# Optimization experiments

Measured on AMD Instinct MI355X. Metric: run time of the kernel, lower is better.

Reference implementation:

```python
"""Hybrid YOCO-style decoder trunk: forgetting-attention (FoX) layers, then multi-head latent attention (MLA) layers that all read ONE shared compressed K/V.

Each layer (post-norm, DeepNorm residual scaling):
  x <- LN(alpha*x + 0.5*SwiGLU_1(x))        first macaron half-step FFN
  x <- LN(alpha*x + Mixer(x))                FoX (first DEPTH//2 layers) or MLA (rest)
  x <- LN(alpha*x + 0.5*SwiGLU_2(x))        second macaron half-step FFN
  x <- LN(alpha*x + sigmoid(x Wg + bg) * (p[i] Wp))   per-layer input embedding
The MLA latent c_kv, decoupled rotary key k_rope and up-projected K_nope / V are computed
once from the residual stream leaving the last FoX layer and reused by every MLA layer.

Inputs:  x (BATCH, SEQ, D_MODEL) float32, p (DEPTH, BATCH, SEQ, PLE_DIM) float32, weights.
Output:  (BATCH, SEQ, D_MODEL).
"""
import jax, jax.numpy as jnp
from jax import lax

D_MODEL = 1024
BATCH = 8
SEQ = 4096
DEPTH = 2

N_A = DEPTH // 2
N_B = DEPTH - N_A
PLE_DIM = 256
FOX_HEADS = 16
FOX_HEAD_DIM = D_MODEL // FOX_HEADS
FOX_IN = 3 * D_MODEL + FOX_HEADS
FOX_GATE_BIAS = 3.0
MLA_HEADS = 16
QK_NOPE_DIM = 128
QK_ROPE_DIM = 64
V_HEAD_DIM = 128
Q_LORA_RANK = 384
KV_LORA_RANK = 256
ROPE_THETA = 10000.0
D_FF = 2816
BLOCK_Q = 128
LN_EPS = 1e-5
RMS_EPS = 1e-6
ALPHA = (2 * DEPTH) ** 0.25
BETA = (8 * DEPTH) ** -0.25


def layer_norm(x, g, b):
    xf = x.astype(jnp.float32)
    mu = jnp.mean(xf, axis=-1, keepdims=True)
    xc = xf - mu
    var = jnp.mean(xc * xc, axis=-1, keepdims=True)
    y = xc * lax.rsqrt(var + LN_EPS) * g.astype(jnp.float32) + b.astype(jnp.float32)
    return y.astype(x.dtype)


def rms_norm(x, g):
    xf = x.astype(jnp.float32)
    y = xf * lax.rsqrt(jnp.mean(xf * xf, axis=-1, keepdims=True) + RMS_EPS) * g.astype(jnp.float32)
    return y.astype(x.dtype)


def post_norm(x, delta, g, b):
    return layer_norm(ALPHA * x + delta, g, b)


def swiglu(x, w_in, w_out):
    h = x @ w_in
    gate, up = h[..., :D_FF], h[..., D_FF:]
    return (jax.nn.silu(gate) * up) @ w_out


def rope_tables(seq_len):
    half = QK_ROPE_DIM // 2
    inv = ROPE_THETA ** (-jnp.arange(half, dtype=jnp.float32) * (2.0 / QK_ROPE_DIM))
    ang = jnp.arange(seq_len, dtype=jnp.float32)[:, None] * inv[None, :]
    return jnp.cos(ang), jnp.sin(ang)


def rope(x, cos, sin):
    half = x.shape[-1] // 2
    xf = x.astype(jnp.float32)
    x1, x2 = xf[..., :half], xf[..., half:]
    return jnp.concatenate([x1 * cos - x2 * sin, x2 * cos + x1 * sin], axis=-1).astype(x.dtype)


def causal_block_attention(score_fn, v):
    '''Causal softmax attention swept over 128-query blocks.
    score_fn(start) -> float32 logits [B,H,BLOCK_Q,S] for queries start..start+BLOCK_Q-1.
    v: [B,S,H,Dv]. Returns [B,S,H,Dv].'''
    B, S, H, Dv = v.shape
    n_blocks = S // BLOCK_Q
    k_pos = jnp.arange(S)

    def one_block(blk):
        start = blk * BLOCK_Q
        s = score_fn(start)
        q_pos = start + jnp.arange(BLOCK_Q)
        s = jnp.where(k_pos[None, :] <= q_pos[:, None], s, -jnp.inf)
        w = jax.nn.softmax(s, axis=-1).astype(v.dtype)
        return jnp.einsum('bhqk,bkhd->bqhd', w, v)

    o = lax.map(one_block, jnp.arange(n_blocks))
    return jnp.moveaxis(o, 0, 1).reshape(B, S, H, Dv)


def fox_mixer(x, w_in, b_f, w_o):
    '''Forgetting attention: logit[t,s] = q_t.k_s/sqrt(d) + sum_{s<j<=t} log f_j, no positional encoding.'''
    B, S, _ = x.shape
    h = x @ w_in
    q = h[..., :D_MODEL].reshape(B, S, FOX_HEADS, FOX_HEAD_DIM)
    k = h[..., D_MODEL:2 * D_MODEL].reshape(B, S, FOX_HEADS, FOX_HEAD_DIM)
    v = h[..., 2 * D_MODEL:3 * D_MODEL].reshape(B, S, FOX_HEADS, FOX_HEAD_DIM)
    f_logit = h[..., 3 * D_MODEL:].astype(jnp.float32) + b_f.astype(jnp.float32)
    cum = jnp.cumsum(jax.nn.log_sigmoid(f_logit), axis=1).transpose(0, 2, 1)
    scale = FOX_HEAD_DIM ** -0.5

    def scores(start):
        qb = lax.dynamic_slice_in_dim(q, start, BLOCK_Q, axis=1)
        cb = lax.dynamic_slice_in_dim(cum, start, BLOCK_Q, axis=2)
        s = jnp.einsum('bqhd,bkhd->bhqk', qb, k).astype(jnp.float32) * scale
        return s + cb[:, :, :, None] - cum[:, :, None, :]

    o = causal_block_attention(scores, v)
    return o.reshape(B, S, D_MODEL) @ w_o


def shared_kv(x, w_down, kv_norm, w_up, cos, sin):
    '''MLA key/value side, computed once from the stream after the last FoX layer.'''
    B, S, _ = x.shape
    h = x @ w_down
    c_kv = rms_norm(h[..., :KV_LORA_RANK], kv_norm)
    k_rope = rope(h[..., KV_LORA_RANK:], cos, sin)
    kv = jnp.einsum('bsc,chd->bshd', c_kv, w_up)
    return kv[..., :QK_NOPE_DIM], k_rope, kv[..., QK_NOPE_DIM:]


def mla_mixer(x, w_dq, q_norm, w_uq, w_o, k_nope, k_rope, v, cos, sin):
    B, S, _ = x.shape
    c_q = rms_norm(x @ w_dq, q_norm)
    q = jnp.einsum('bsc,chd->bshd', c_q, w_uq)
    q_nope = q[..., :QK_NOPE_DIM]
    q_rope = rope(q[..., QK_NOPE_DIM:], cos[:, None, :], sin[:, None, :])
    scale = (QK_NOPE_DIM + QK_ROPE_DIM) ** -0.5

    def scores(start):
        qn = lax.dynamic_slice_in_dim(q_nope, start, BLOCK_Q, axis=1)
        qr = lax.dynamic_slice_in_dim(q_rope, start, BLOCK_Q, axis=1)
        s = jnp.einsum('bqhd,bkhd->bhqk', qn, k_nope) + jnp.einsum('bqhr,bkr->bhqk', qr, k_rope)
        return s.astype(jnp.float32) * scale

    o = causal_block_attention(scores, v)
    return o.reshape(B, S, MLA_HEADS * V_HEAD_DIM) @ w_o


def setup_inputs(seed: int = 0) -> dict:
    key = jax.random.key(seed)
    ks = iter(jax.random.split(key, 32))
    f32 = jnp.float32

    def nrm(shape, fan_in, scale=1.0):
        return jax.random.normal(next(ks), shape, f32) * (scale * fan_in ** -0.5)

    def gain(shape):
        return 1.0 + 0.02 * jax.random.normal(next(ks), shape, f32)

    def small(shape, s=0.02):
        return s * jax.random.normal(next(ks), shape, f32)

    x = jax.random.normal(next(ks), (BATCH, SEQ, D_MODEL), f32)
    p = jax.random.normal(next(ks), (DEPTH, BATCH, SEQ, PLE_DIM), f32)
    ffn1_w_in = nrm((DEPTH, D_MODEL, 2 * D_FF), D_MODEL)
    ffn1_w_out = nrm((DEPTH, D_FF, D_MODEL), D_FF, BETA)
    ffn2_w_in = nrm((DEPTH, D_MODEL, 2 * D_FF), D_MODEL)
    ffn2_w_out = nrm((DEPTH, D_FF, D_MODEL), D_FF, BETA)
    ln_g = gain((DEPTH, 4, D_MODEL))
    ln_b = small((DEPTH, 4, D_MODEL))
    ple_w_gate = nrm((DEPTH, D_MODEL, D_MODEL), D_MODEL)
    ple_b_gate = small((DEPTH, D_MODEL))
    ple_w_proj = nrm((DEPTH, PLE_DIM, D_MODEL), PLE_DIM, BETA)
    fox_w_in = nrm((N_A, D_MODEL, FOX_IN), D_MODEL)
    fox_w_in = fox_w_in.at[:, :, 2 * D_MODEL:3 * D_MODEL].multiply(BETA)
    fox_b_f = FOX_GATE_BIAS + 0.5 * jax.random.normal(next(ks), (N_A, FOX_HEADS), f32)
    fox_w_o = nrm((N_A, D_MODEL, D_MODEL), D_MODEL, BETA)
    mla_w_dq = nrm((N_B, D_MODEL, Q_LORA_RANK), D_MODEL)
    mla_q_norm = gain((N_B, Q_LORA_RANK))
    mla_w_uq = nrm((N_B, Q_LORA_RANK, MLA_HEADS, QK_NOPE_DIM + QK_ROPE_DIM), Q_LORA_RANK)
    mla_w_o = nrm((N_B, MLA_HEADS * V_HEAD_DIM, D_MODEL), MLA_HEADS * V_HEAD_DIM, BETA)
    kv_w_down = nrm((D_MODEL, KV_LORA_RANK + QK_ROPE_DIM), D_MODEL)
    kv_norm = gain((KV_LORA_RANK,))
    kv_w_up = nrm((KV_LORA_RANK, MLA_HEADS, QK_NOPE_DIM + V_HEAD_DIM), KV_LORA_RANK)
    kv_w_up = kv_w_up.at[:, :, QK_NOPE_DIM:].multiply(BETA)
    return {'x': x, 'p': p,
            'ffn1_w_in': ffn1_w_in, 'ffn1_w_out': ffn1_w_out,
            'ffn2_w_in': ffn2_w_in, 'ffn2_w_out': ffn2_w_out,
            'ln_g': ln_g, 'ln_b': ln_b,
            'ple_w_gate': ple_w_gate, 'ple_b_gate': ple_b_gate, 'ple_w_proj': ple_w_proj,
            'fox_w_in': fox_w_in, 'fox_b_f': fox_b_f, 'fox_w_o': fox_w_o,
            'mla_w_dq': mla_w_dq, 'mla_q_norm': mla_q_norm, 'mla_w_uq': mla_w_uq, 'mla_w_o': mla_w_o,
            'kv_w_down': kv_w_down, 'kv_norm': kv_norm, 'kv_w_up': kv_w_up}


def reference(x, p, ffn1_w_in, ffn1_w_out, ffn2_w_in, ffn2_w_out, ln_g, ln_b,
              ple_w_gate, ple_b_gate, ple_w_proj, fox_w_in, fox_b_f, fox_w_o,
              mla_w_dq, mla_q_norm, mla_w_uq, mla_w_o, kv_w_down, kv_norm, kv_w_up):
    S = x.shape[1]
    cos, sin = rope_tables(S)
    k_nope = k_rope = v_shared = None
    for i in range(DEPTH):
        if i == N_A:
            k_nope, k_rope, v_shared = shared_kv(x, kv_w_down, kv_norm, kv_w_up, cos, sin)
        x = post_norm(x, 0.5 * swiglu(x, ffn1_w_in[i], ffn1_w_out[i]), ln_g[i, 0], ln_b[i, 0])
        if i < N_A:
            mix = fox_mixer(x, fox_w_in[i], fox_b_f[i], fox_w_o[i])
        else:
            j = i - N_A
            mix = mla_mixer(x, mla_w_dq[j], mla_q_norm[j], mla_w_uq[j], mla_w_o[j],
                            k_nope, k_rope, v_shared, cos, sin)
        x = post_norm(x, mix, ln_g[i, 1], ln_b[i, 1])
        x = post_norm(x, 0.5 * swiglu(x, ffn2_w_in[i], ffn2_w_out[i]), ln_g[i, 2], ln_b[i, 2])
        gate = jax.nn.sigmoid((x @ ple_w_gate[i] + ple_b_gate[i]).astype(jnp.float32)).astype(x.dtype)
        x = post_norm(x, gate * (p[i] @ ple_w_proj[i]), ln_g[i, 3], ln_b[i, 3])
    return x
```

## Files before the change

### kernel.hip

```cpp
#include <hip/hip_runtime.h>
#include <hip/hip_cooperative_groups.h>
#include <cstdio>
#include <cstdint>
#include <cmath>
namespace cg = cooperative_groups;
#ifndef MULTI_LAUNCH
#define MULTI_LAUNCH 0
#endif
namespace pg8 {
#define PG8_LAS __attribute__((address_space(3)))
typedef unsigned short bf16_t;
typedef short bf16x8 __attribute__((ext_vector_type(8)));
typedef float f32x4 __attribute__((ext_vector_type(4)));
typedef unsigned u32x4 __attribute__((ext_vector_type(4)));
constexpr int BM = 256, BK = 64, HALF = 128, HTB = HALF * BK * 2  , STAGE_BYTES = 8 * HTB, NXCD = 8, WGM = 8;

__host__ __device__ __forceinline__ int lds_byte(int r, int c) { const int st = (r >> 4) * 2 + (c >> 5), rr = r & 15, cc = c & 31, ob = rr * 64 + cc * 2; return st * 1024 + (ob ^ (((ob >> 9) & 1) << 5)); }
__host__ __device__ __forceinline__ void stage_rc(int b, int& R, int& C) { const int st = b / 1024, sb = b % 1024, swz = sb ^ (((sb >> 9) & 1) << 5); R = (st >> 1) * 16 + swz / 64; C = (st & 1) * 32 + (swz % 64) / 2; }
__host__ __device__ __forceinline__ int perm32(int rho) { const int n = rho >> 4, i = rho & 15; return 8 * (i >> 2) + 4 * n + (i & 3); }

struct Unit { int pm, pn; };
struct Gemm { const bf16_t* A; const bf16_t* Bt; int M, N, K; };

struct StaticOrder {
// ... 283 lines not shown
                    for (int n = 0; n < 2; ++n) acc[a][b][m][n] = (f32x4){0.f, 0.f, 0.f, 0.f};
        cur = nxt; cA = nA; cB = nB; ++ui;
        if constexpr (ALIGN_EPI) { if (wr == 1) PG8_BAR; }
    }
    PG8_WAIT_V(0);
    if constexpr (!ALIGN_EPI) { if (wr == 0) PG8_BAR; }
    PG8_BAR;
    if constexpr (Epi::AFTER_DRAIN) { E.fused(acc, cur, wr, wc, fr, fq, lds, wid, lane); S.done(cur); }
#undef PG8_SA
#undef PG8_SB
#undef PG8_STAGE
#undef PG8_LDA
#undef PG8_LDB
#undef PG8_MMA
#undef PG8_WAIT_V
#undef PG8_WAIT_L
#undef PG8_BAR
#undef PG8_SCHED
}
}
namespace att {
#define ALAS __attribute__((address_space(3)))
typedef unsigned short bf16_t;
typedef short bf16x8 __attribute__((ext_vector_type(8)));
typedef short s16x4 __attribute__((ext_vector_type(4)));
typedef float f32x16 __attribute__((ext_vector_type(16)));
typedef float f32x4 __attribute__((ext_vector_type(4)));
typedef unsigned u32x4 __attribute__((ext_vector_type(4)));
typedef unsigned u32x2 __attribute__((ext_vector_type(2)));
typedef float f32x2_t __attribute__((ext_vector_type(2))); typedef __bf16 bf16x2_t __attribute__((ext_vector_type(2)));
__device__ __forceinline__ unsigned cvtpk(float lo, float hi) { f32x2_t v = {lo, hi}; bf16x2_t b = __builtin_convertvector(v, bf16x2_t); return __builtin_bit_cast(unsigned, b); }
__device__ __forceinline__ s16x4 vtr(const ALAS unsigned char* p) { return __builtin_bit_cast(s16x4, __builtin_amdgcn_ds_read_tr16_b64_v4i16((ALAS s16x4*)p)); }

template <int DQK, int DN, int DV, bool BIAS>
__device__ __forceinline__ void attn_unit(ALAS unsigned char* lds, const unsigned char* wsb, unsigned qoff, int qp, unsigned knoff, int knp, unsigned kroff, int krp,
                                          unsigned voff, int vp, unsigned ooff, int op, const float* nb, int q0) {
    constexpr int KP = DQK * 2 + 16, KBUF = 64 * KP, VBUF = 64 * DV * 2, OFF_V = 2 * KBUF, OFF_B = OFF_V + 2 * VBUF;
    constexpr int NKN = DN / 64, NKR = (DQK - DN) / 64, NVC = DV / 64, NST = DQK / 16, NDB = DV / 32;
    int tid_ = threadIdx.x; asm volatile("" : "+v"(tid_));
    const int tid = tid_, lane = tid & 63, r32 = lane & 31, hi = lane >> 5; const int wid = __builtin_amdgcn_readfirstlane(tid >> 6);
    const int NT = (q0 + 256) / 64;
    const int qrow = q0 + 32 * wid + r32, qmin = q0 + 32 * wid, qmax = qmin + 31;
    const int skey = tid >> 3, sc = tid & 7;
    const unsigned lkn = (unsigned)(skey * knp * 2 + sc * 16), lkr = (unsigned)(skey * krp * 2 + sc * 16), lv = (unsigned)(skey * vp * 2 + sc * 16);
    const unsigned tkn = 64u * (unsigned)knp * 2u, tkr = 64u * (unsigned)krp * 2u, tv = 64u * (unsigned)vp * 2u;
    u32x4 kreg[NKN + NKR], vreg[NVC]; f32x4 breg = (f32x4){0.f, 0.f, 0.f, 0.f};
#define ATT_LOADK(t) do { \
    _Pragma("unroll") for (int i_ = 0; i_ < NKN; ++i_) kreg[i_] = *(const u32x4*)(wsb + (size_t)(knoff + (unsigned)(t) * tkn + lkn) + i_ * 128); \
    _Pragma("unroll") for (int i_ = 0; i_ < NKR; ++i_) kreg[NKN + i_] = *(const u32x4*)(wsb + (size_t)(kroff + (unsigned)(t) * tkr + lkr) + i_ * 128); \
    if (BIAS) { if (tid < 16) breg = *(const f32x4*)(nb + 64 * (t) + 4 * tid); } } while (0)
#define ATT_LOADV(t) do { \
    _Pragma("unroll") for (int i_ = 0; i_ < NVC; ++i_) vreg[i_] = *(const u32x4*)(wsb + (size_t)(voff + (unsigned)(t) * tv + lv) + i_ * 128); } while (0)
#define ATT_STORE(buf) do { \
    _Pragma("unroll") for (int i_ = 0; i_ < NKN + NKR; ++i_) *(ALAS u32x4*)(lds + (buf) * KBUF + skey * KP + sc * 16 + i_ * 128) = kreg[i_]; \
    _Pragma("unroll") for (int i_ = 0; i_ < NVC; ++i_) *(ALAS u32x4*)(lds + OFF_V + (buf) * VBUF + (2 * i_ + (sc >> 2)) * 4096 + skey * 64 + (sc & 3) * 16) = vreg[i_]; \
    if (BIAS) { if (tid < 16) *(ALAS f32x4*)(lds + OFF_B + (buf) * 256 + tid * 16) = breg; } } while (0)
    ATT_LOADK(0); ATT_LOADV(0);
    bf16x8 qr[NST];
#pragma unroll
    for (int st = 0; st < NST; ++st) qr[st] = *(const bf16x8*)(wsb + (size_t)(qoff + (unsigned)(qrow * qp * 2 + 16 * hi)) + 32 * st);
    f32x16 o[NDB];
#pragma unroll
    for (int db = 0; db < NDB; ++db)
#pragma unroll
        for (int r = 0; r < 16; ++r) o[db][r] = 0.f;
    float mrun = -INFINITY, lrun = 0.f;
    ATT_STORE(0);
    __syncthreads();
    for (int t = 0; t < NT; ++t) {
        const int buf = t & 1;
        if (t + 1 < NT) ATT_LOADK(t + 1);
        if (64 * t <= qmax) {
            const ALAS unsigned char* kb = lds + buf * KBUF + r32 * KP + hi * 16;
            f32x16 p0, p1;
#pragma unroll
            for (int r = 0; r < 16; ++r) { p0[r] = 0.f; p1[r] = 0.f; }
#pragma unroll
            for (int st = 0; st < NST; ++st) {
                const bf16x8 k0 = *(const ALAS bf16x8*)(kb + st * 32), k1 = *(const ALAS bf16x8*)(kb + 32 * KP + st * 32);
                p0 = __builtin_amdgcn_mfma_f32_32x32x16_bf16(k0, qr[st], p0, 0, 0, 0);
                p1 = __builtin_amdgcn_mfma_f32_32x32x16_bf16(k1, qr[st], p1, 0, 0, 0);
            }
            if (BIAS) {
                const ALAS float* bb = (const ALAS float*)(lds + OFF_B + buf * 256);
#pragma unroll
                for (int g = 0; g < 4; ++g) { const f32x4 b0 = *(const ALAS f32x4*)(bb + 8 * g + 4 * hi), b1 = *(const ALAS f32x4*)(bb + 32 + 8 * g + 4 * hi);
#pragma unroll
                    for (int e = 0; e < 4; ++e) { p0[4 * g + e] += b0[e]; p1[4 * g + e] += b1[e]; } }
            }
            if (64 * t + 63 > qmin) {
#pragma unroll
                for (int r = 0; r < 16; ++r) { const int key = 64 * t + (r & 3) + 8 * (r >> 2) + 4 * hi;
                    if (key > qrow) p0[r] = -INFINITY; if (key + 32 > qrow) p1[r] = -INFINITY; }
            }
            float mx = fmaxf(p0[0], p1[0]);
#pragma unroll
            for (int r = 1; r < 16; ++r) mx = fmaxf(mx, fmaxf(p0[r], p1[r]));
            mx = fmaxf(mx, __shfl_xor(mx, 32));
            const float mn = fmaxf(mrun, mx), al = __builtin_amdgcn_exp2f(mrun - mn);
            mrun = mn;
            float sum = 0.f;
#pragma unroll
            for (int r = 0; r < 16; ++r) { p0[r] = __builtin_amdgcn_exp2f(p0[r] - mn); p1[r] = __builtin_amdgcn_exp2f(p1[r] - mn); sum += p0[r] + p1[r]; }
            lrun = lrun * al + sum;
            if (__any(al != 1.0f)) {
#pragma unroll
                for (int db = 0; db < NDB; ++db)
#pragma unroll
                    for (int r = 0; r < 16; ++r) o[db][r] *= al;
            }
            u32x4 pw[4];
#pragma unroll
            for (int s = 0; s < 2; ++s) {
                pw[s] = (u32x4){cvtpk(p0[8 * s], p0[8 * s + 1]), cvtpk(p0[8 * s + 2], p0[8 * s + 3]), cvtpk(p0[8 * s + 4], p0[8 * s + 5]), cvtpk(p0[8 * s + 6], p0[8 * s + 7])};
                pw[2 + s] = (u32x4){cvtpk(p1[8 * s], p1[8 * s + 1]), cvtpk(p1[8 * s + 2], p1[8 * s + 3]), cvtpk(p1[8 * s + 4], p1[8 * s + 5]), cvtpk(p1[8 * s + 6], p1[8 * s + 7])};
            }
            __builtin_amdgcn_sched_barrier(0);
            if (t + 1 < NT) ATT_LOADV(t + 1);
            const ALAS unsigned char* vb = lds + OFF_V + buf * VBUF + ((lane >> 4) & 1) * 32 + (lane & 3) * 8 + (4 * hi + ((lane & 15) >> 2)) * 64;
#pragma unroll
            for (int db = 0; db < NDB; ++db)
#pragma unroll
                for (int s = 0; s < 4; ++s) {
                    const s16x4 lo = vtr(vb + db * 4096 + s * 1024), hh = vtr(vb + db * 4096 + s * 1024 + 512);
                    const bf16x8 vf = (bf16x8){lo[0], lo[1], lo[2], lo[3], hh[0], hh[1], hh[2], hh[3]};
                    o[db] = __builtin_amdgcn_mfma_f32_32x32x16_bf16(vf, __builtin_bit_cast(bf16x8, pw[s]), o[db], 0, 0, 0);
                    if (s == 3) __builtin_amdgcn_sched_barrier(0);
                }
        }
        if (t + 1 < NT) { if (64 * t > qmax) ATT_LOADV(t + 1); ATT_STORE(buf ^ 1); }
        __syncthreads();
    }
    const float lt = lrun + __shfl_xor(lrun, 32), inv = 1.0f / lt;
    bf16_t* orow = (bf16_t*)(const_cast<unsigned char*>(wsb) + (size_t)(ooff + (unsigned)(qrow * op * 2 + 8 * hi)));
#pragma unroll
    for (int db = 0; db < NDB; ++db)
#pragma unroll
        for (int g = 0; g < 4; ++g) { u32x2 w; w.x = cvtpk(o[db][4 * g] * inv, o[db][4 * g + 1] * inv); w.y = cvtpk(o[db][4 * g + 2] * inv, o[db][4 * g + 3] * inv);
            *(u32x2*)(orow + 32 * db + 8 * g) = w; }
#undef ATT_LOADK
#undef ATT_LOADV
#undef ATT_STORE
}
}
#define LAS __attribute__((address_space(3)))
typedef unsigned short bf16;
typedef float f32x4 __attribute__((ext_vector_type(4)));
typedef float f32x2 __attribute__((ext_vector_type(2)));
typedef unsigned u32x4 __attribute__((ext_vector_type(4)));
typedef unsigned u32x2 __attribute__((ext_vector_type(2)));
constexpr int NB = 8, SEQ = 4096, DM = 1024, MT = NB * SEQ, DFF = 2816, PLED = 256, MH = MT / 2;
constexpr float ALPHA = 1.4142135623730951f, LN_EPS = 1e-5f, RMS_EPS = 1e-6f, LOG2E = 1.4426950408889634f;
constexpr size_t MiB = 1u << 20, QMiB = 1u << 18;
constexpr size_t WS_FIN = 0;
constexpr size_t WS_FOUT = 44 * MiB;
constexpr size_t WS_PG = 66 * MiB;
constexpr size_t WS_PP = 70 * MiB;
constexpr size_t WS_FOXIN = 71 * MiB;
constexpr size_t WS_FOXO = 71 * MiB + 26 * QMiB;
constexpr size_t WS_DQ = WS_FOXO + 2 * MiB;
constexpr size_t WS_UQ = WS_DQ + 1 * MiB;
constexpr size_t WS_MO = WS_UQ + 9 * QMiB;
constexpr size_t WS_KVD = WS_MO + 4 * MiB;
constexpr size_t WS_KVUP = WS_KVD + 1 * MiB;
constexpr size_t WS_RCOS = 90 * MiB, WS_RSIN = 90 * MiB + 2 * QMiB;
constexpr size_t WS_STATS = 91 * MiB;
constexpr size_t WS_CTL = 91 * MiB + 2 * QMiB;
constexpr size_t CTL_BYTES = 64 * 1024;
constexpr size_t WS_XB = 92 * MiB;
constexpr size_t WS_CKV = 156 * MiB;
constexpr size_t WS_KROPE = 172 * MiB;
constexpr size_t WS_CQB = 176 * MiB;
constexpr size_t WS_R = 200 * MiB;
constexpr size_t WS_H = WS_R;
constexpr size_t WS_KVDF = WS_R + 176 * MiB;
constexpr size_t WS_FQ = WS_R, WS_FK = WS_R + 64 * MiB, WS_FV = WS_R + 128 * MiB, WS_FLOG = WS_R + 192 * MiB, WS_FNB = WS_R + 194 * MiB;
constexpr size_t WS_PBF = WS_R, WS_PPA = WS_R + 16 * MiB;
constexpr size_t WS_CQF = WS_R;
constexpr size_t WS_QM = WS_R, WS_KN = WS_R + 96 * MiB, WS_VV = WS_R + 160 * MiB, WS_OO = WS_R + 224 * MiB;
constexpr size_t WS_END = 512 * MiB;
static_assert(WS_KVUP + 2 * MiB <= WS_RCOS && WS_OO + 64 * MiB <= WS_END && WS_KVDF + 64 * MiB <= WS_END, "ws map");

constexpr int LDS_BYTES = 147456, LDS_BAR_OFF = 131072 + 1024;
constexpr int NPHASE = 30;

struct Args { const float* in[21]; float* out; unsigned char* ws; int lo, hi, G, pad; };
static_assert(sizeof(Args) == 200, "Args layout");
__device__ const double ROPE_INV[32] = {1.0, 0.7498942093324559, 0.5623413251903491, 0.4216965034285822, 0.31622776601683794, 0.23713737056616552, 0.1778279410038923, 0.1333521432163324, 0.1, 0.07498942093324558, 0.05623413251903491, 0.042169650342858224, 0.03162277660168379, 0.023713737056616554, 0.01778279410038923, 0.01333521432163324, 0.01, 0.007498942093324558, 0.005623413251903491, 0.004216965034285823, 0.0031622776601683794, 0.0023713737056616554, 0.0017782794100389228, 0.001333521432163324, 0.001, 0.0007498942093324559, 0.0005623413251903491, 0.00042169650342858224, 0.00031622776601683794, 0.00023713737056616554, 0.00017782794100389227, 0.0001333521432163324};

__device__ __forceinline__ unsigned f2bf(float f) { unsigned u = __builtin_bit_cast(unsigned, f); return (u + 0x7fffu + ((u >> 16) & 1u)) >> 16; }
__device__ __forceinline__ unsigned pk2(float lo, float hi) { return f2bf(lo) | (f2bf(hi) << 16); }
__device__ __forceinline__ float wave_sum(float v) {
#pragma unroll
    for (int o = 1; o < 64; o <<= 1) v += __shfl_xor(v, o);
    return v;
}
struct Ctx { int tid, lane, wave, vcu, G, gw, NGW, bx; LAS unsigned char* lds; };

__device__ __forceinline__ int dst_row(int n, int mode) {
    if (mode == 1) { const int up = n >= DFF ? 1 : 0, j = n - up * DFF; return (j >> 7) * 256 + up * 128 + (j & 127); }
    if (mode == 2) { const int h = n / 192, w = n % 192; if (w < 128) return n; const int i = w - 128; return h * 192 + 128 + 2 * (i & 31) + (i >> 5); }
    return n;
}
__device__ __forceinline__ void transpose_mat(const Ctx& C, const float* W, int K, int N, bf16* WT, int mode) {
    LAS float* scr = (LAS float*)(C.lds + C.wave * 16384);
    const int nblk = (N + 31) / 32, nitems = (K / 64) * nblk, lane = C.lane;
    for (int it = C.gw; it < nitems; it += C.NGW) {
        const int kb = it / nblk, nb = it % nblk, k0 = 64 * kb, n0 = 32 * nb;
        const int nn = n0 + (lane & 31);
// ... 182 lines not shown
}
template <class Epi> __device__ __forceinline__ void run_gemm(LAS unsigned char* lds, const bf16* A, const bf16* Bt, int M, int N, int K, int G, int bx, const Epi& E) {
    asm volatile("" : "+s"(K));
    pg8::Gemm g{A, Bt, M, N, K}; pg8::StaticOrder S; S.init(M, N, G, bx);
    pg8::gemm_phase<Epi, pg8::StaticOrder, true, true>(lds, g, S, E);
}

__global__ void __launch_bounds__(512, 2) fwd(Args a) {
    __shared__ __attribute__((aligned(16))) unsigned char lds_raw[LDS_BYTES];
    LAS unsigned char* lds = (LAS unsigned char*)lds_raw;
    const int lo = a.lo, hi = a.hi;
    if (threadIdx.x < 4) ((LAS unsigned*)(lds + LDS_BAR_OFF))[threadIdx.x] = 0u;
    __syncthreads();
    if (hi - lo > 1) (void)xcd_barrier_post((unsigned*)(a.ws + WS_CTL), (volatile LAS unsigned*)(lds + LDS_BAR_OFF));
#define PH_BEGIN Ctx C; { int bx_ = blockIdx.x; asm volatile("" : "+s"(bx_)); C.tid = threadIdx.x; asm volatile("" : "+v"(C.tid)); C.lane = C.tid & 63; C.wave = __builtin_amdgcn_readfirstlane(C.tid >> 6); C.G = kargi<192>(); \
        C.vcu = (C.G % 8 == 0) ? (bx_ % 8) * (C.G / 8) + bx_ / 8 : bx_; C.gw = C.vcu * 8 + C.wave; C.NGW = C.G * 8; C.lds = lds; C.bx = bx_; } \
        unsigned char* ws = (unsigned char*)kargb<176>(); float* Y = (float*)kargb<168>()
#define KARG(k) kargb<(k) * 8>()
#define x_in KARG(0)
#define p_in KARG(1)
#define ln_g KARG(6)
#define ln_b KARG(7)
#define XB ((bf16*)(ws + WS_XB))
#define H ((bf16*)(ws + WS_H))
#define STATS ((float*)(ws + WS_STATS))
#define RC ((float*)(ws + WS_RCOS))
#define RS ((float*)(ws + WS_RSIN))
#define WFIN(l, f) ((bf16*)(ws + WS_FIN + (size_t)((l) * 2 + (f)) * 11 * MiB))
#define WFOUT(l, f) ((bf16*)(ws + WS_FOUT + (size_t)((l) * 2 + (f)) * 22 * QMiB))
#define WPG(l) ((bf16*)(ws + WS_PG + (size_t)(l) * 2 * MiB))
#define WPP(l) ((bf16*)(ws + WS_PP + (size_t)(l) * 2 * QMiB))
#define LNG(l, k) (ln_g + ((l) * 4 + (k)) * DM)
#define LNB(l, k) (ln_b + ((l) * 4 + (k)) * DM)
#ifndef PHASE_MASK
#define PHASE_MASK 0xffffffffull
#endif
#define IN(k) ((((unsigned long long)PHASE_MASK >> (k)) & 1ull) && lo <= (k) && (k) < hi)
#define SEAM(k) do { if ((k) + 1 < hi) { if ((k) == 0) cg::this_grid().sync(); else { XcdBarrier b_; b_.bar = (unsigned*)(ws + WS_CTL); b_.x = xb_xcc_id(); b_.st = (volatile LAS unsigned*)(lds + LDS_BAR_OFF); xcd_barrier(b_); } } } while (0)

    if (IN(0)) { PH_BEGIN;
        for (int l = 0; l < 2; ++l) {
            transpose_mat(C, KARG(2) + (size_t)l * DM * 2 * DFF, DM, 2 * DFF, WFIN(l, 0), 1);
            transpose_mat(C, KARG(4) + (size_t)l * DM * 2 * DFF, DM, 2 * DFF, WFIN(l, 1), 1);
            transpose_mat(C, KARG(3) + (size_t)l * DFF * DM, DFF, DM, WFOUT(l, 0), 0);
            transpose_mat(C, KARG(5) + (size_t)l * DFF * DM, DFF, DM, WFOUT(l, 1), 0);
            transpose_mat(C, KARG(8) + (size_t)l * DM * DM, DM, DM, WPG(l), 0);
            transpose_mat(C, KARG(10) + (size_t)l * PLED * DM, PLED, DM, WPP(l), 0);
        }
        transpose_mat(C, KARG(11), DM, 3088, (bf16*)(ws + WS_FOXIN), 0);
        zero_rows(C, (bf16*)(ws + WS_FOXIN), DM, 3088, 3328);
        transpose_mat(C, KARG(13), DM, DM, (bf16*)(ws + WS_FOXO), 0);
        transpose_mat(C, KARG(14), DM, 384, (bf16*)(ws + WS_DQ), 0);
        zero_rows(C, (bf16*)(ws + WS_DQ), DM, 384, 512);
        transpose_mat(C, KARG(16), 384, 3072, (bf16*)(ws + WS_UQ), 2);
        transpose_mat(C, KARG(17), 2048, DM, (bf16*)(ws + WS_MO), 0);
        transpose_mat(C, KARG(18), DM, 320, (bf16*)(ws + WS_KVD), 0);
        zero_rows(C, (bf16*)(ws + WS_KVD), DM, 320, 512);
        transpose_mat(C, KARG(20), 256, 4096, (bf16*)(ws + WS_KVUP), 0);
        cvt_rows(C, x_in, XB, (size_t)MT * DM);
        rope_tables(C, RC, RS);
        __syncthreads();
        SEAM(0);
    }
#pragma unroll
    for (int l = 0; l < 2; ++l) {
        const int P = 1 + (l == 0 ? 0 : 13);
        if (l == 0) {
            if (IN(1)) { PH_BEGIN; run_gemm(lds, XB, WFIN(0, 0), MT, 2 * DFF, DM, C.G, C.bx, pg8::EpiSwiGLU{H, DFF}); SEAM(1); }
            if (IN(2)) { PH_BEGIN; run_gemm(lds, H, WFOUT(0, 0), MT, DM, DFF, C.G, C.bx, pg8::EpiRes{Y, x_in, STATS, nullptr, nullptr, ALPHA, 0.5f, 0, 0}); SEAM(2); }
            if (IN(3)) { PH_BEGIN; ln_phase(C, Y, LNG(0, 0), LNB(0, 0), XB, STATS, false); SEAM(3); }
#define FQ ((bf16*)(ws + WS_FQ))
#define FK ((bf16*)(ws + WS_FK))
#define FV ((bf16*)(ws + WS_FV))
#define FLOG ((float*)(ws + WS_FLOG))
#define FNB ((float*)(ws + WS_FNB))
            if (IN(4)) { PH_BEGIN; run_gemm(lds, XB, (bf16*)(ws + WS_FOXIN), MT, 3328, DM, C.G, C.bx, pg8::EpiFox{FQ, FK, FV, FLOG, 0.125f * LOG2E}); SEAM(4); }
            if (IN(5)) { PH_BEGIN; scan_phase(C, FLOG, KARG(12), FNB); SEAM(5); }
            if (IN(6)) { PH_BEGIN;
                for (int v = C.vcu; v < 256; v += C.G) { const int bh = v >> 1, s = v & 1, bb = bh >> 4, h = bh & 15; const unsigned base = (unsigned)(((size_t)bb * SEQ * DM + h * 64) * 2);
                    for (int j = 0; j < 8; ++j) { const int gi = j >> 1, qb = (j & 1) ? 4 * gi + 3 - s : 4 * gi + s;
                        att::attn_unit<64, 64, 64, true>(lds, ws, (unsigned)WS_FQ + base, DM, (unsigned)WS_FK + base, DM, 0u, 0, (unsigned)WS_FV + base, DM, (unsigned)WS_FQ + base, DM, FNB + (size_t)bh * SEQ, qb * 256); } }
                SEAM(6);
            }
            if (IN(7)) { PH_BEGIN; run_gemm(lds, FQ, (bf16*)(ws + WS_FOXO), MT, DM, DM, C.G, C.bx, pg8::EpiRes{Y, nullptr, STATS, LNG(0, 0), LNB(0, 0), ALPHA, 1.0f, 1, 0}); SEAM(7); }
            if (IN(8)) { PH_BEGIN; ln_phase(C, Y, LNG(0, 1), LNB(0, 1), XB, STATS, false); SEAM(8); }
        } else {
#define CKV ((bf16*)(ws + WS_CKV))
#define KROPE ((bf16*)(ws + WS_KROPE))
#define CQB ((bf16*)(ws + WS_CQB))
#define KVDF ((float*)(ws + WS_KVDF))
#define CQF ((float*)(ws + WS_CQF))
#define QM ((bf16*)(ws + WS_QM))
#define KN ((bf16*)(ws + WS_KN))
#define VV ((bf16*)(ws + WS_VV))
#define OO ((bf16*)(ws + WS_OO))
            const float qs = 0.07216878364870322f * LOG2E;
            if (IN(14)) { PH_BEGIN; run_gemm(lds, XB, (bf16*)(ws + WS_KVD), MT, 512, DM, C.G, C.bx, pg8::EpiF32{KVDF, 512});
                          run_gemm(lds, XB, WFIN(1, 0), MT, 2 * DFF, DM, C.G, C.bx, pg8::EpiSwiGLU{H, DFF}); SEAM(14); }
            if (IN(15)) { PH_BEGIN; kvpost_phase(C, KVDF, KARG(19), RC, RS, CKV, KROPE);
                          run_gemm(lds, H, WFOUT(1, 0), MT, DM, DFF, C.G, C.bx, pg8::EpiRes{Y, nullptr, STATS, LNG(0, 3), LNB(0, 3), ALPHA, 0.5f, 1, 0}); SEAM(15); }
            if (IN(16)) { PH_BEGIN; ln_phase(C, Y, LNG(1, 0), LNB(1, 0), XB, STATS, false); SEAM(16); }
            if (IN(17)) { PH_BEGIN; run_gemm(lds, XB, (bf16*)(ws + WS_DQ), MT, 512, DM, C.G, C.bx, pg8::EpiF32{CQF, 512}); SEAM(17); }
            if (IN(18)) { PH_BEGIN; cqpost_phase(C, CQF, KARG(15), CQB); SEAM(18); }
#pragma unroll
            for (int hf = 0; hf < 2; ++hf) {
                const int pg = hf == 0 ? 19 : 21, pa = hf == 0 ? 20 : 22;
                if (IN(pg)) { PH_BEGIN;
                    if (hf == 1) run_gemm(lds, OO, (bf16*)(ws + WS_MO), MH, DM, 2048, C.G, C.bx, pg8::EpiRes{Y, nullptr, STATS, LNG(1, 0), LNB(1, 0), ALPHA, 1.0f, 1, 0});
                    run_gemm(lds, CQB + (size_t)hf * MH * 384, (bf16*)(ws + WS_UQ), MH, 3072, 384, C.G, C.bx, pg8::EpiQ{QM, RC, RS, qs});
                    run_gemm(lds, CKV + (size_t)hf * MH * 256, (bf16*)(ws + WS_KVUP), MH, 4096, 256, C.G, C.bx, pg8::EpiKV{KN, VV});
                    SEAM(pg);
                }
                if (IN(pa)) { PH_BEGIN;
                    for (int v = C.vcu; v < 256; v += C.G) { const int bh = v >> 2, s = v & 3, bl = bh >> 4, h = bh & 15; const unsigned lrow = (unsigned)bl * SEQ, grow = (unsigned)(4 * hf + bl) * SEQ;
                        for (int j = 0; j < 4; ++j) { const int gi = j >> 1, qb = (j & 1) ? 8 * gi + 7 - s : 8 * gi + s;
                            att::attn_unit<192, 128, 128, false>(lds, ws, (unsigned)WS_QM + (lrow * 3072 + h * 192) * 2, 3072, (unsigned)WS_KN + (lrow * 2048 + h * 128) * 2, 2048, (unsigned)WS_KROPE + grow * 64 * 2, 64,
                                                                 (unsigned)WS_VV + (lrow * 2048 + h * 128) * 2, 2048, (unsigned)WS_OO + (lrow * 2048 + h * 128) * 2, 2048, nullptr, qb * 256); } }
                    SEAM(pa);
                }
            }
            if (IN(23)) { PH_BEGIN; run_gemm(lds, OO, (bf16*)(ws + WS_MO), MH, DM, 2048, C.G, C.bx, pg8::EpiRes{Y, nullptr, STATS, LNG(1, 0), LNB(1, 0), ALPHA, 1.0f, 1, MH}); SEAM(23); }
            if (IN(24)) { PH_BEGIN; ln_phase(C, Y, LNG(1, 1), LNB(1, 1), XB, STATS, false); SEAM(24); }
        }
        const int Q0 = l == 0 ? 9 : 25;
        if (IN(Q0)) { PH_BEGIN; run_gemm(lds, XB, WFIN(l, 1), MT, 2 * DFF, DM, C.G, C.bx, pg8::EpiSwiGLU{H, DFF}); SEAM(Q0); }
        if (IN(Q0 + 1)) { PH_BEGIN; run_gemm(lds, H, WFOUT(l, 1), MT, DM, DFF, C.G, C.bx, pg8::EpiRes{Y, nullptr, STATS, LNG(l, 1), LNB(l, 1), ALPHA, 0.5f, 1, 0}); SEAM(Q0 + 1); }
        if (IN(Q0 + 2)) { PH_BEGIN; ln_phase(C, Y, LNG(l, 2), LNB(l, 2), XB, STATS, false); cvt_rows(C, p_in + (size_t)l * MT * PLED, (bf16*)(ws + WS_PBF), (size_t)MT * PLED); SEAM(Q0 + 2); }
        if (IN(Q0 + 3)) { PH_BEGIN; bf16* PPA = (bf16*)(ws + WS_PPA);
            run_gemm(lds, (bf16*)(ws + WS_PBF), WPP(l), MT, DM, PLED, C.G, C.bx, pg8::EpiBf16P{PPA, DM});
            run_gemm(lds, XB, WPG(l), MT, DM, DM, C.G, C.bx, pg8::EpiPle{Y, STATS, LNG(l, 2), LNB(l, 2), KARG(9) + l * DM, PPA, ALPHA}); SEAM(Q0 + 3); }
        if (IN(Q0 + 4)) { PH_BEGIN; ln_phase(C, Y, LNG(l, 3), LNB(l, 3), XB, STATS, l == 1); SEAM(Q0 + 4); }
        (void)P;
    }
}

extern "C" void kernel_launch(void* const* d_in, const int* in_sizes, int n_in, void* d_out, int out_size, void* d_ws, size_t ws_size, hipStream_t stream) {
    static int grid = 0;
    if (grid == 0) {
        if (n_in != 21 || out_size != MT * DM || ws_size < WS_END) { fprintf(stderr, "kernel_launch: unexpected shapes: n_in %d out %d ws %zu (need %zu)\n", n_in, out_size, ws_size, (size_t)WS_END); grid = -1; return; }
        int dev = 0, cus = 0;
        if (hipGetDevice(&dev) != hipSuccess || hipDeviceGetAttribute(&cus, hipDeviceAttributeMultiprocessorCount, dev) != hipSuccess) { grid = -1; return; }
        int per_cu = 0;
        if (hipOccupancyMaxActiveBlocksPerMultiprocessor(&per_cu, (const void*)fwd, 512, 0) != hipSuccess || per_cu < 1) fprintf(stderr, "kernel_launch: occupancy query says %d\n", per_cu);
        (void)hipGetLastError();
        grid = cus;
    }
    if (grid < 0) return;
    if (hipMemsetAsync((char*)d_ws + WS_CTL, 0, CTL_BYTES, stream) != hipSuccess) { fprintf(stderr, "kernel_launch: memset failed\n"); return; }
    Args a{};
// ... 12 lines not shown
```

Before: 5.694 ms.

## Restructure attention inner loop with split-wave QK/PV overlap and explicit LDS prefetch

Rewrites the attention unit's inner loop. QK and PV now use hand-scheduled ds_read sequences with explicit lgkmcnt waits so LDS reads overlap MFMAs. The default non-PIPE path triple-buffers V and splits the workgroup into two wave groups, one of which runs PV for the previous tile while the other runs QK and softmax for the current one. FoX attention output now goes to a separate buffer instead of overwriting Q, and an ATT_REPEAT benchmarking knob is added. The trade-off is more LDS, more registers, and an extra barrier at the end of each unit.

Measured after the change: 5.573 ms. 1.02x faster.

```diff
diff --git a/kernel.hip b/kernel.hip
--- a/kernel.hip
+++ b/kernel.hip
@@ -339,10 +339,10 @@
 __device__ __forceinline__ unsigned cvtpk(float lo, float hi) { f32x2_t v = {lo, hi}; bf16x2_t b = __builtin_convertvector(v, bf16x2_t); return __builtin_bit_cast(unsigned, b); }
 __device__ __forceinline__ s16x4 vtr(const ALAS unsigned char* p) { return __builtin_bit_cast(s16x4, __builtin_amdgcn_ds_read_tr16_b64_v4i16((ALAS s16x4*)p)); }
 
-template <int DQK, int DN, int DV, bool BIAS>
+template <int DQK, int DN, int DV, bool BIAS, bool PIPE>
 __device__ __forceinline__ void attn_unit(ALAS unsigned char* lds, const unsigned char* wsb, unsigned qoff, int qp, unsigned knoff, int knp, unsigned kroff, int krp,
                                           unsigned voff, int vp, unsigned ooff, int op, const float* nb, int q0) {
-    constexpr int KP = DQK * 2 + 16, KBUF = 64 * KP, VBUF = 64 * DV * 2, OFF_V = 2 * KBUF, OFF_B = OFF_V + 2 * VBUF;
+    constexpr int KP = DQK * 2 + 16, KBUF = 64 * KP, VBUF = 64 * DV * 2, OFF_V = 2 * KBUF, OFF_B = OFF_V + 3 * VBUF;
     constexpr int NKN = DN / 64, NKR = (DQK - DN) / 64, NVC = DV / 64, NST = DQK / 16, NDB = DV / 32;
     int tid_ = threadIdx.x; asm volatile("" : "+v"(tid_));
     const int tid = tid_, lane = tid & 63, r32 = lane & 31, hi = lane >> 5; const int wid = __builtin_amdgcn_readfirstlane(tid >> 6);
@@ -358,10 +358,12 @@
     if (BIAS) { if (tid < 16) breg = *(const f32x4*)(nb + 64 * (t) + 4 * tid); } } while (0)
 #define ATT_LOADV(t) do { \
     _Pragma("unroll") for (int i_ = 0; i_ < NVC; ++i_) vreg[i_] = *(const u32x4*)(wsb + (size_t)(voff + (unsigned)(t) * tv + lv) + i_ * 128); } while (0)
-#define ATT_STORE(buf) do { \
+#define ATT_STOREK(buf) do { \
     _Pragma("unroll") for (int i_ = 0; i_ < NKN + NKR; ++i_) *(ALAS u32x4*)(lds + (buf) * KBUF + skey * KP + sc * 16 + i_ * 128) = kreg[i_]; \
-    _Pragma("unroll") for (int i_ = 0; i_ < NVC; ++i_) *(ALAS u32x4*)(lds + OFF_V + (buf) * VBUF + (2 * i_ + (sc >> 2)) * 4096 + skey * 64 + (sc & 3) * 16) = vreg[i_]; \
     if (BIAS) { if (tid < 16) *(ALAS f32x4*)(lds + OFF_B + (buf) * 256 + tid * 16) = breg; } } while (0)
+#define ATT_STOREV(buf) do { \
+    _Pragma("unroll") for (int i_ = 0; i_ < NVC; ++i_) *(ALAS u32x4*)(lds + OFF_V + (buf) * VBUF + (2 * i_ + (sc >> 2)) * 4096 + skey * 64 + (sc & 3) * 16) = vreg[i_]; } while (0)
+    const int Tw = qmax >> 6;
     ATT_LOADK(0); ATT_LOADV(0);
     bf16x8 qr[NST];
 #pragma unroll
@@ -372,72 +374,94 @@
 #pragma unroll
         for (int r = 0; r < 16; ++r) o[db][r] = 0.f;
     float mrun = -INFINITY, lrun = 0.f;
-    ATT_STORE(0);
+    ATT_STOREK(0); ATT_STOREV(0);
+    if constexpr (PIPE) { ATT_LOADK(1); ATT_STOREK(1); }
+    __syncthreads();
+    f32x16 pc0, pc1, pn0, pn1; u32x4 pw[4];
+#define ATT_KRD(st) do { if constexpr ((st) < NST) { asm volatile("ds_read_b128 %0, %1 offset:%2" : "=v"(kf[(st) < NST ? (st) : 0][0]) : "v"(kaddr), "n"((st) * 32)); \
+                                                     asm volatile("ds_read_b128 %0, %1 offset:%2" : "=v"(kf[(st) < NST ? (st) : 0][1]) : "v"(kaddr), "n"(32 * KP + (st) * 32)); } } while (0)
+#define ATT_QKS(P0, P1, st) do { if constexpr ((st) < NST) { ATT_KRD((st) + PF); \
+                        asm volatile("s_waitcnt lgkmcnt(%2)" : "+v"(kf[(st) < NST ? (st) : 0][0]), "+v"(kf[(st) < NST ? (st) : 0][1]) : "n"(2 * ((NST - 1 - (st)) < PF ? (NST - 1 - (st)) : PF))); \
+                        P0 = __builtin_amdgcn_mfma_f32_32x32x16_bf16(kf[(st) < NST ? (st) : 0][0], qr[(st) < NST ? (st) : 0], P0, 0, 0, 0); \
+                        P1 = __builtin_amdgcn_mfma_f32_32x32x16_bf16(kf[(st) < NST ? (st) : 0][1], qr[(st) < NST ? (st) : 0], P1, 0, 0, 0); } } while (0)
+#define ATT_QK(P0, P1, kbuf) do { \
+        const unsigned kaddr = (unsigned)(uintptr_t)(lds + (kbuf) * KBUF + r32 * KP + hi * 16); \
+        if (BIAS) { const ALAS float* bb = (const ALAS float*)(lds + OFF_B + (kbuf) * 256); \
+            _Pragma("unroll") for (int g = 0; g < 4; ++g) { const f32x4 b0 = *(const ALAS f32x4*)(bb + 8 * g + 4 * hi), b1 = *(const ALAS f32x4*)(bb + 32 + 8 * g + 4 * hi); \
+                _Pragma("unroll") for (int e = 0; e < 4; ++e) { P0[4 * g + e] = b0[e]; P1[4 * g + e] = b1[e]; } } \
+        } else { _Pragma("unroll") for (int r = 0; r < 16; ++r) { P0[r] = 0.f; P1[r] = 0.f; } } \
+        { constexpr int PF = 3; bf16x8 kf[NST][2]; \
+          ATT_KRD(0); ATT_KRD(1); ATT_KRD(2); \
+          ATT_QKS(P0, P1, 0); ATT_QKS(P0, P1, 1); ATT_QKS(P0, P1, 2); ATT_QKS(P0, P1, 3); ATT_QKS(P0, P1, 4); ATT_QKS(P0, P1, 5); \
+          ATT_QKS(P0, P1, 6); ATT_QKS(P0, P1, 7); ATT_QKS(P0, P1, 8); ATT_QKS(P0, P1, 9); ATT_QKS(P0, P1, 10); ATT_QKS(P0, P1, 11); } } while (0)
+#define ATT_SOFTMAX(t) \
+        if (64 * (t) + 63 > qmin) { \
+            _Pragma("unroll") for (int r = 0; r < 16; ++r) { const int key = 64 * (t) + (r & 3) + 8 * (r >> 2) + 4 * hi; \
+                if (key > qrow) pc0[r] = -INFINITY; if (key + 32 > qrow) pc1[r] = -INFINITY; } } \
+        { float mx = fmaxf(pc0[0], pc1[0]); \
+          _Pragma("unroll") for (int r = 1; r < 16; ++r) mx = fmaxf(mx, fmaxf(pc0[r], pc1[r])); \
+          mx = fmaxf(mx, __shfl_xor(mx, 32)); \
+          const float mn = fmaxf(mrun, mx), al = __builtin_amdgcn_exp2f(mrun - mn); \
+          mrun = mn; \
+          pc0 = pc0 - mn; pc1 = pc1 - mn; \
+          _Pragma("unroll") for (int r = 0; r < 16; ++r) { pc0[r] = __builtin_amdgcn_exp2f(pc0[r]); pc1[r] = __builtin_amdgcn_exp2f(pc1[r]); } \
+          { const f32x16 ps = pc0 + pc1; const float sum = ((ps[0] + ps[1]) + (ps[2] + ps[3])) + ((ps[4] + ps[5]) + (ps[6] + ps[7])) + ((ps[8] + ps[9]) + (ps[10] + ps[11])) + ((ps[12] + ps[13]) + (ps[14] + ps[15])); \
+            lrun = lrun * al + sum; } \
+          if (__any(al != 1.0f)) { _Pragma("unroll") for (int db = 0; db < NDB; ++db) o[db] = o[db] * al; } \
+          _Pragma("unroll") for (int s = 0; s < 2; ++s) { \
+              pw[s] = (u32x4){cvtpk(pc0[8 * s], pc0[8 * s + 1]), cvtpk(pc0[8 * s + 2], pc0[8 * s + 3]), cvtpk(pc0[8 * s + 4], pc0[8 * s + 5]), cvtpk(pc0[8 * s + 6], pc0[8 * s + 7])}; \
+              pw[2 + s] = (u32x4){cvtpk(pc1[8 * s], pc1[8 * s + 1]), cvtpk(pc1[8 * s + 2], pc1[8 * s + 3]), cvtpk(pc1[8 * s + 4], pc1[8 * s + 5]), cvtpk(pc1[8 * s + 6], pc1[8 * s + 7])}; } }
+#define ATT_VRD(j) do { if constexpr ((j) < NJ) { asm volatile("ds_read_b64_tr_b16 %0, %1 offset:%2" : "=v"(vlo[(j) < NJ ? (j) : 0]) : "v"(vaddr), "n"(((j) >> 2) * 4096 + ((j) & 3) * 1024)); \
+                                                  asm volatile("ds_read_b64_tr_b16 %0, %1 offset:%2" : "=v"(vhi[(j) < NJ ? (j) : 0]) : "v"(vaddr), "n"(((j) >> 2) * 4096 + ((j) & 3) * 1024 + 512)); } } while (0)
+#define ATT_PVS(j) do { if constexpr ((j) < NJ) { ATT_VRD((j) + PF2); \
+                        asm volatile("s_waitcnt lgkmcnt(%2)" : "+v"(vlo[(j) < NJ ? (j) : 0]), "+v"(vhi[(j) < NJ ? (j) : 0]) : "n"(2 * ((NJ - 1 - (j)) < PF2 ? (NJ - 1 - (j)) : PF2))); \
+                        { const s16x4 lo_ = vlo[(j) < NJ ? (j) : 0], hh_ = vhi[(j) < NJ ? (j) : 0]; const bf16x8 vf = (bf16x8){lo_[0], lo_[1], lo_[2], lo_[3], hh_[0], hh_[1], hh_[2], hh_[3]}; \
+                          o[((j) < NJ ? (j) : 0) >> 2] = __builtin_amdgcn_mfma_f32_32x32x16_bf16(vf, __builtin_bit_cast(bf16x8, pw[(j) & 3]), o[((j) < NJ ? (j) : 0) >> 2], 0, 0, 0); } } } while (0)
+#define ATT_PV(vbuf) do { \
+        const unsigned vaddr = (unsigned)(uintptr_t)(lds + OFF_V + (vbuf) * VBUF + ((lane >> 4) & 1) * 32 + (lane & 3) * 8 + (4 * hi + ((lane & 15) >> 2)) * 64); \
+        constexpr int NJ = NDB * 4, PF2 = 4; s16x4 vlo[NJ], vhi[NJ]; \
+        ATT_VRD(0); ATT_VRD(1); ATT_VRD(2); ATT_VRD(3); \
+        ATT_PVS(0); ATT_PVS(1); ATT_PVS(2); ATT_PVS(3); ATT_PVS(4); ATT_PVS(5); ATT_PVS(6); ATT_PVS(7); \
+        ATT_PVS(8); ATT_PVS(9); ATT_PVS(10); ATT_PVS(11); ATT_PVS(12); ATT_PVS(13); ATT_PVS(14); ATT_PVS(15); } while (0)
+    if constexpr (PIPE) {
+    ATT_QK(pc0, pc1, 0);
     __syncthreads();
     for (int t = 0; t < NT; ++t) {
-        const int buf = t & 1;
-        if (t + 1 < NT) ATT_LOADK(t + 1);
-        if (64 * t <= qmax) {
-            const ALAS unsigned char* kb = lds + buf * KBUF + r32 * KP + hi * 16;
-            f32x16 p0, p1;
-#pragma unroll
-            for (int r = 0; r < 16; ++r) { p0[r] = 0.f; p1[r] = 0.f; }
-#pragma unroll
-            for (int st = 0; st < NST; ++st) {
-                const bf16x8 k0 = *(const ALAS bf16x8*)(kb + st * 32), k1 = *(const ALAS bf16x8*)(kb + 32 * KP + st * 32);
-                p0 = __builtin_amdgcn_mfma_f32_32x32x16_bf16(k0, qr[st], p0, 0, 0, 0);
-                p1 = __builtin_amdgcn_mfma_f32_32x32x16_bf16(k1, qr[st], p1, 0, 0, 0);
-            }
-            if (BIAS) {
-                const ALAS float* bb = (const ALAS float*)(lds + OFF_B + buf * 256);
-#pragma unroll
-                for (int g = 0; g < 4; ++g) { const f32x4 b0 = *(const ALAS f32x4*)(bb + 8 * g + 4 * hi), b1 = *(const ALAS f32x4*)(bb + 32 + 8 * g + 4 * hi);
-#pragma unroll
-                    for (int e = 0; e < 4; ++e) { p0[4 * g + e] += b0[e]; p1[4 * g + e] += b1[e]; } }
-            }
-            if (64 * t + 63 > qmin) {
-#pragma unroll
-                for (int r = 0; r < 16; ++r) { const int key = 64 * t + (r & 3) + 8 * (r >> 2) + 4 * hi;
-                    if (key > qrow) p0[r] = -INFINITY; if (key + 32 > qrow) p1[r] = -INFINITY; }
-            }
-            float mx = fmaxf(p0[0], p1[0]);
-#pragma unroll
-            for (int r = 1; r < 16; ++r) mx = fmaxf(mx, fmaxf(p0[r], p1[r]));
-            mx = fmaxf(mx, __shfl_xor(mx, 32));
-            const float mn = fmaxf(mrun, mx), al = __builtin_amdgcn_exp2f(mrun - mn);
-            mrun = mn;
-            float sum = 0.f;
-#pragma unroll
-            for (int r = 0; r < 16; ++r) { p0[r] = __builtin_amdgcn_exp2f(p0[r] - mn); p1[r] = __builtin_amdgcn_exp2f(p1[r] - mn); sum += p0[r] + p1[r]; }
-            lrun = lrun * al + sum;
-            if (__any(al != 1.0f)) {
-#pragma unroll
-                for (int db = 0; db < NDB; ++db)
-#pragma unroll
-                    for (int r = 0; r < 16; ++r) o[db][r] *= al;
-            }
-            u32x4 pw[4];
-#pragma unroll
-            for (int s = 0; s < 2; ++s) {
-                pw[s] = (u32x4){cvtpk(p0[8 * s], p0[8 * s + 1]), cvtpk(p0[8 * s + 2], p0[8 * s + 3]), cvtpk(p0[8 * s + 4], p0[8 * s + 5]), cvtpk(p0[8 * s + 6], p0[8 * s + 7])};
-                pw[2 + s] = (u32x4){cvtpk(p1[8 * s], p1[8 * s + 1]), cvtpk(p1[8 * s + 2], p1[8 * s + 3]), cvtpk(p1[8 * s + 4], p1[8 * s + 5]), cvtpk(p1[8 * s + 6], p1[8 * s + 7])};
-            }
-            __builtin_amdgcn_sched_barrier(0);
-            if (t + 1 < NT) ATT_LOADV(t + 1);
-            const ALAS unsigned char* vb = lds + OFF_V + buf * VBUF + ((lane >> 4) & 1) * 32 + (lane & 3) * 8 + (4 * hi + ((lane & 15) >> 2)) * 64;
-#pragma unroll
-            for (int db = 0; db < NDB; ++db)
-#pragma unroll
-                for (int s = 0; s < 4; ++s) {
-                    const s16x4 lo = vtr(vb + db * 4096 + s * 1024), hh = vtr(vb + db * 4096 + s * 1024 + 512);
-                    const bf16x8 vf = (bf16x8){lo[0], lo[1], lo[2], lo[3], hh[0], hh[1], hh[2], hh[3]};
-                    o[db] = __builtin_amdgcn_mfma_f32_32x32x16_bf16(vf, __builtin_bit_cast(bf16x8, pw[s]), o[db], 0, 0, 0);
-                    if (s == 3) __builtin_amdgcn_sched_barrier(0);
-                }
+        if (t + 2 < NT) ATT_LOADK(t + 2);
+        if (t + 1 < NT) ATT_LOADV(t + 1);
+        if (t < Tw) {
+            ATT_QK(pn0, pn1, (t + 1) & 1);
+            ATT_SOFTMAX(t)
+            ATT_PV(t & 1);
+            pc0 = pn0; pc1 = pn1;
+        } else if (t == Tw) {
+            ATT_SOFTMAX(t)
+            ATT_PV(t & 1);
         }
-        if (t + 1 < NT) { if (64 * t > qmax) ATT_LOADV(t + 1); ATT_STORE(buf ^ 1); }
+        if (t + 2 < NT) ATT_STOREK(t & 1);
+        if (t + 1 < NT) ATT_STOREV((t + 1) & 1);
         __syncthreads();
     }
+    } else {
+    const bool g1 = wid >= 4; int v3 = 0, v3p = 2;
+    for (int t = 0; t < NT; ++t) {
+        if (t + 1 < NT) { ATT_LOADK(t + 1); ATT_LOADV(t + 1); }
+        if (g1 && t >= 1 && t - 1 <= Tw) ATT_PV(v3p);
+        if (t <= Tw) { ATT_QK(pc0, pc1, t & 1); ATT_SOFTMAX(t) }
+        if (!g1 && t <= Tw) ATT_PV(v3);
+        v3p = v3; v3 = (v3 == 2) ? 0 : v3 + 1;
+        if (t + 1 < NT) { ATT_STOREK((t + 1) & 1); ATT_STOREV(v3); }
+        __syncthreads();
+    }
+    if (g1 && NT - 1 <= Tw) ATT_PV(v3p);
+    }
+#undef ATT_KRD
+#undef ATT_QKS
+#undef ATT_QK
+#undef ATT_SOFTMAX
+#undef ATT_VRD
+#undef ATT_PVS
+#undef ATT_PV
     const float lt = lrun + __shfl_xor(lrun, 32), inv = 1.0f / lt;
     bf16_t* orow = (bf16_t*)(const_cast<unsigned char*>(wsb) + (size_t)(ooff + (unsigned)(qrow * op * 2 + 8 * hi)));
 #pragma unroll
@@ -445,9 +469,11 @@
 #pragma unroll
         for (int g = 0; g < 4; ++g) { u32x2 w; w.x = cvtpk(o[db][4 * g] * inv, o[db][4 * g + 1] * inv); w.y = cvtpk(o[db][4 * g + 2] * inv, o[db][4 * g + 3] * inv);
             *(u32x2*)(orow + 32 * db + 8 * g) = w; }
+    __syncthreads();
 #undef ATT_LOADK
 #undef ATT_LOADV
-#undef ATT_STORE
+#undef ATT_STOREK
+#undef ATT_STOREV
 }
 }
 #define LAS __attribute__((address_space(3)))
@@ -481,7 +507,7 @@
 constexpr size_t WS_R = 200 * MiB;
 constexpr size_t WS_H = WS_R;
 constexpr size_t WS_KVDF = WS_R + 176 * MiB;
-constexpr size_t WS_FQ = WS_R, WS_FK = WS_R + 64 * MiB, WS_FV = WS_R + 128 * MiB, WS_FLOG = WS_R + 192 * MiB, WS_FNB = WS_R + 194 * MiB;
+constexpr size_t WS_FQ = WS_R, WS_FK = WS_R + 64 * MiB, WS_FV = WS_R + 128 * MiB, WS_FLOG = WS_R + 192 * MiB, WS_FNB = WS_R + 194 * MiB, WS_FO = WS_R + 196 * MiB;
 constexpr size_t WS_PBF = WS_R, WS_PPA = WS_R + 16 * MiB;
 constexpr size_t WS_CQF = WS_R;
 constexpr size_t WS_QM = WS_R, WS_KN = WS_R + 96 * MiB, WS_VV = WS_R + 160 * MiB, WS_OO = WS_R + 224 * MiB;
@@ -730,6 +756,9 @@
 #define WPP(l) ((bf16*)(ws + WS_PP + (size_t)(l) * 2 * QMiB))
 #define LNG(l, k) (ln_g + ((l) * 4 + (k)) * DM)
 #define LNB(l, k) (ln_b + ((l) * 4 + (k)) * DM)
+#ifndef ATT_REPEAT
+#define ATT_REPEAT 1
+#endif
 #ifndef PHASE_MASK
 #define PHASE_MASK 0xffffffffull
 #endif
@@ -775,12 +804,13 @@
             if (IN(4)) { PH_BEGIN; run_gemm(lds, XB, (bf16*)(ws + WS_FOXIN), MT, 3328, DM, C.G, C.bx, pg8::EpiFox{FQ, FK, FV, FLOG, 0.125f * LOG2E}); SEAM(4); }
             if (IN(5)) { PH_BEGIN; scan_phase(C, FLOG, KARG(12), FNB); SEAM(5); }
             if (IN(6)) { PH_BEGIN;
+                for (int rep_ = 0; rep_ < ATT_REPEAT; ++rep_)
                 for (int v = C.vcu; v < 256; v += C.G) { const int bh = v >> 1, s = v & 1, bb = bh >> 4, h = bh & 15; const unsigned base = (unsigned)(((size_t)bb * SEQ * DM + h * 64) * 2);
                     for (int j = 0; j < 8; ++j) { const int gi = j >> 1, qb = (j & 1) ? 4 * gi + 3 - s : 4 * gi + s;
-                        att::attn_unit<64, 64, 64, true>(lds, ws, (unsigned)WS_FQ + base, DM, (unsigned)WS_FK + base, DM, 0u, 0, (unsigned)WS_FV + base, DM, (unsigned)WS_FQ + base, DM, FNB + (size_t)bh * SEQ, qb * 256); } }
+                        att::attn_unit<64, 64, 64, true, false>(lds, ws, (unsigned)WS_FQ + base, DM, (unsigned)WS_FK + base, DM, 0u, 0, (unsigned)WS_FV + base, DM, (unsigned)WS_FO + base, DM, FNB + (size_t)bh * SEQ, qb * 256); } }
                 SEAM(6);
             }
-            if (IN(7)) { PH_BEGIN; run_gemm(lds, FQ, (bf16*)(ws + WS_FOXO), MT, DM, DM, C.G, C.bx, pg8::EpiRes{Y, nullptr, STATS, LNG(0, 0), LNB(0, 0), ALPHA, 1.0f, 1, 0}); SEAM(7); }
+            if (IN(7)) { PH_BEGIN; run_gemm(lds, (bf16*)(ws + WS_FO), (bf16*)(ws + WS_FOXO), MT, DM, DM, C.G, C.bx, pg8::EpiRes{Y, nullptr, STATS, LNG(0, 0), LNB(0, 0), ALPHA, 1.0f, 1, 0}); SEAM(7); }
             if (IN(8)) { PH_BEGIN; ln_phase(C, Y, LNG(0, 1), LNB(0, 1), XB, STATS, false); SEAM(8); }
         } else {
 #define CKV ((bf16*)(ws + WS_CKV))
@@ -810,9 +840,10 @@
                     SEAM(pg);
                 }
                 if (IN(pa)) { PH_BEGIN;
+                    for (int rep_ = 0; rep_ < ATT_REPEAT; ++rep_)
                     for (int v = C.vcu; v < 256; v += C.G) { const int bh = v >> 2, s = v & 3, bl = bh >> 4, h = bh & 15; const unsigned lrow = (unsigned)bl * SEQ, grow = (unsigned)(4 * hf + bl) * SEQ;
                         for (int j = 0; j < 4; ++j) { const int gi = j >> 1, qb = (j & 1) ? 8 * gi + 7 - s : 8 * gi + s;
-                            att::attn_unit<192, 128, 128, false>(lds, ws, (unsigned)WS_QM + (lrow * 3072 + h * 192) * 2, 3072, (unsigned)WS_KN + (lrow * 2048 + h * 128) * 2, 2048, (unsigned)WS_KROPE + grow * 64 * 2, 64,
+                            att::attn_unit<192, 128, 128, false, false>(lds, ws, (unsigned)WS_QM + (lrow * 3072 + h * 192) * 2, 3072, (unsigned)WS_KN + (lrow * 2048 + h * 128) * 2, 2048, (unsigned)WS_KROPE + grow * 64 * 2, 64,
                                                                  (unsigned)WS_VV + (lrow * 2048 + h * 128) * 2, 2048, (unsigned)WS_OO + (lrow * 2048 + h * 128) * 2, 2048, nullptr, qb * 256); } }
                     SEAM(pa);
                 }
```
